# Kernel tuning notes

Hardware: AMD Instinct MI355X
Metric: run time of the kernel (lower is better)

The kernel has to match this reference:

```python
"""One inference step of a single-layer hybrid decoder (parallel pooling + retention branches merged by
sigmoid gates, then a ConvFFN-style gated MLP), with Gemma-2 sandwich RMSNorm around both sub-layers.

Inputs:
  x_prompt   (BATCH, SEQ, D_MODEL)            new sequences, positions 0..SEQ-1
  x_sample   (DEC_BATCH, DEC_SEQ, D_MODEL)    new tokens at positions PAST_LEN..PAST_LEN+DEC_SEQ-1
  state_pool (DEC_BATCH, POOL_MAX-1, D_POOL)  last 15 pooling-branch input rows
  state_ret  (DEC_BATCH, N_HEADS, DK, DV)     retention recurrent state
  state_conv (DEC_BATCH, CONV_K-1, 2*D_FF)    last 2 up-projected FFN rows
  weights    (see setup_inputs)
Outputs (tuple):
  y_prompt        (BATCH, SEQ, D_MODEL)
  y_sample        (DEC_BATCH, DEC_SEQ, D_MODEL)
  new_pool_prompt (BATCH, POOL_MAX-1, D_POOL)
  new_ret_prompt  (BATCH, N_HEADS, DK, DV)
  new_conv_prompt (BATCH, CONV_K-1, 2*D_FF)
  new_pool_sample (DEC_BATCH, POOL_MAX-1, D_POOL)
  new_ret_sample  (DEC_BATCH, N_HEADS, DK, DV)
  new_conv_sample (DEC_BATCH, CONV_K-1, 2*D_FF)
"""
import jax, jax.numpy as jnp
from jax import lax

D_MODEL = 2048
BATCH = 4
SEQ = 2048
DEPTH = 1
DEC_BATCH = 128
DEC_SEQ = 8
PAST_LEN = 16384

POOL_WINDOWS = (2, 4, 8, 16)
POOL_MAX = 16
D_POOL = D_MODEL // 2
POOL_GROUP = D_POOL // 4
POOL_OUT_GROUP = D_MODEL // 4
N_HEADS = 8
DK = 128
DV = 256
D_QK = N_HEADS * DK
D_V = N_HEADS * DV
RET_CHUNK = 128
ROPE_BASE = 10000.0
D_FF = 5632
CONV_K = 3
EPS = 1e-6

IN_SPLITS = (D_POOL, D_QK, D_QK, D_V, D_V, D_MODEL, D_MODEL)
N_IN = sum(IN_SPLITS)


def _split_points(sizes):
    pts, acc = [], 0
    for s in sizes[:-1]:
        acc += s
        pts.append(acc)
    return pts


def rmsnorm(x, g):
    x32 = x.astype(jnp.float32)
    y = x32 * lax.rsqrt(jnp.mean(x32 * x32, axis=-1, keepdims=True) + EPS)
    return (y * g.astype(jnp.float32)).astype(x.dtype)


def rotary(x, pos):
    half = DK // 2
    theta = ROPE_BASE ** (-jnp.arange(half, dtype=jnp.float32) / half)
    ang = pos.astype(jnp.float32)[:, None] * theta[None, :]
    cos = jnp.cos(ang)[None, :, None, :]
    sin = jnp.sin(ang)[None, :, None, :]
    x32 = x.astype(jnp.float32)
    x1, x2 = x32[..., :half], x32[..., half:]
    return jnp.concatenate([x1 * cos - x2 * sin, x2 * cos + x1 * sin], axis=-1)


def pool_mix(u_ext, pos, w_pool, pool_scale):
    """u_ext: (B, POOL_MAX-1+L, D_POOL) with POOL_MAX-1 preceding rows; trailing-window mean minus token."""
    P = POOL_MAX
    L = u_ext.shape[1] - (P - 1)
    u32 = u_ext.astype(jnp.float32)
    cz = jnp.concatenate([jnp.zeros_like(u32[:, :1]), jnp.cumsum(u32, axis=1)], axis=1)
    u = u32[:, P - 1:]
    outs = []
    for g, w in enumerate(POOL_WINDOWS):
        sl = slice(g * POOL_GROUP, (g + 1) * POOL_GROUP)
        wsum = cz[:, P:P + L, sl] - cz[:, P - w:P - w + L, sl]
        cnt = jnp.minimum(w, pos + 1).astype(jnp.float32)[None, :, None]
        z = wsum / cnt - u[:, :, sl]
        outs.append(jnp.einsum('bld,de->ble', z, w_pool[g].astype(jnp.float32)))
    a = jnp.concatenate(outs, axis=-1) * pool_scale.astype(jnp.float32)
    return a.astype(u_ext.dtype)


def retention(q, k, v, state0):
    """Chunkwise-recurrent retention, exact per-token causal: o_n = sum_{m<=n} gamma^(n-m) (q_n.k_m) v_m.
    q,k: (B,L,H,DK) f32, v: (B,L,H,DV) f32, state0: (B,H,DK,DV)."""
    B, L = q.shape[0], q.shape[1]
    C = RET_CHUNK if L % RET_CHUNK == 0 else L
    n = L // C
    log_g = jnp.log(1.0 - 2.0 ** (-5.0 - jnp.arange(N_HEADS, dtype=jnp.float32)))
    idx = jnp.arange(C, dtype=jnp.float32)
    rel = idx[:, None] - idx[None, :]
    dmask = jnp.where(rel >= 0, jnp.exp(jnp.maximum(rel, 0.0)[None] * log_g[:, None, None]), 0.0)
    xi = jnp.exp((idx + 1.0)[None, :] * log_g[:, None])
    zeta = jnp.exp((C - 1.0 - idx)[None, :] * log_g[:, None])
    g_c = jnp.exp(C * log_g)

    def to_chunks(t):
        d = t.shape[-1]
        return t.reshape(B, n, C, N_HEADS, d).transpose(1, 0, 3, 2, 4)

    def step(R, inp):
        qc, kc, vc = inp
        s = jnp.einsum('bhid,bhjd->bhij', qc, kc) * dmask[None]
        o = jnp.einsum('bhij,bhjv->bhiv', s, vc) + \
            jnp.einsum('bhid,bhdv->bhiv', qc, R) * xi[None, :, :, None]
        R = R * g_c[None, :, None, None] + \
            jnp.einsum('bhjd,bhjv->bhdv', kc * zeta[None, :, :, None], vc)
        return R, o

    R, o = lax.scan(step, state0.astype(jnp.float32), (to_chunks(q), to_chunks(k), to_chunks(v)))
    o = o.transpose(1, 0, 3, 2, 4).reshape(B, L, N_HEADS, DV)
    return o, R


def causal_dwconv(u_ext, conv_w, conv_b):
    L = u_ext.shape[1] - (CONV_K - 1)
    y = conv_b[None, None, :]
    for j in range(CONV_K):
        y = y + u_ext[:, j:j + L] * conv_w[j][None, None, :]
    return y


def layer(x, pos, pool_buf, ret_state, conv_buf,
          g_pre_mix, w_in, w_pool, pool_scale, gn_gain, w_out, g_post_mix,
          g_pre_ffn, w_up, conv_w, conv_b, w_down, g_post_ffn):
    B, L, _ = x.shape
    h = rmsnorm(x, g_pre_mix)
    proj = jnp.einsum('bld,dn->bln', h, w_in)
    u_pool, q, k, v, g_ret, g_a, g_r = jnp.split(proj, _split_points(IN_SPLITS), axis=-1)

    pool_ext = jnp.concatenate([pool_buf.astype(u_pool.dtype), u_pool], axis=1)
    a = pool_mix(pool_ext, pos, w_pool, pool_scale)

    q = rotary(q.reshape(B, L, N_HEADS, DK), pos)
    k = rotary(k.reshape(B, L, N_HEADS, DK), pos) * (DK ** -0.5)
    v = v.reshape(B, L, N_HEADS, DV).astype(jnp.float32)
    o, R = retention(q, k, v, ret_state)
    mu = jnp.mean(o, axis=-1, keepdims=True)
    var = jnp.mean(jnp.square(o - mu), axis=-1, keepdims=True)
    o = ((o - mu) * lax.rsqrt(var + EPS)).reshape(B, L, D_V) * gn_gain.astype(jnp.float32)
    r = (jax.nn.silu(g_ret.astype(jnp.float32)) * o).astype(x.dtype)

    m = jax.nn.sigmoid(g_a) * a + jax.nn.sigmoid(g_r) * r
    x1 = x + rmsnorm(jnp.einsum('bld,de->ble', m, w_out), g_post_mix)

    h2 = rmsnorm(x1, g_pre_ffn)
    up = jnp.einsum('bld,df->blf', h2, w_up)
    up_ext = jnp.concatenate([conv_buf.astype(up.dtype), up], axis=1)
    c = causal_dwconv(up_ext, conv_w, conv_b)
    val, gate = c[..., :D_FF], c[..., D_FF:]
    f = jnp.einsum('blf,fd->bld', jax.nn.gelu(gate, approximate=True) * val, w_down)
    y = x1 + rmsnorm(f, g_post_ffn)

    new_pool = pool_ext[:, -(POOL_MAX - 1):]
    new_conv = up_ext[:, -(CONV_K - 1):]
    return y, new_pool, R.astype(x.dtype), new_conv


def setup_inputs(seed: int = 0) -> dict:
    key = jax.random.key(seed)
    ks = jax.random.split(key, 20)
    f32 = jnp.float32
    nrm = lambda k, s: jax.random.normal(k, s, f32)
    return {
        "x_prompt": nrm(ks[0], (BATCH, SEQ, D_MODEL)),
        "x_sample": nrm(ks[1], (DEC_BATCH, DEC_SEQ, D_MODEL)),
        "state_pool": nrm(ks[2], (DEC_BATCH, POOL_MAX - 1, D_POOL)),
        "state_ret": 0.1 * nrm(ks[3], (DEC_BATCH, N_HEADS, DK, DV)),
        "state_conv": nrm(ks[4], (DEC_BATCH, CONV_K - 1, 2 * D_FF)),
        "g_pre_mix": 1.0 + 0.02 * nrm(ks[5], (D_MODEL,)),
        "w_in": nrm(ks[6], (D_MODEL, N_IN)) * D_MODEL ** -0.5,
        "w_pool": nrm(ks[7], (4, POOL_GROUP, POOL_OUT_GROUP)) * POOL_GROUP ** -0.5,
        "pool_scale": 1.0 + 0.1 * nrm(ks[8], (D_MODEL,)),
        "gn_gain": 1.0 + 0.02 * nrm(ks[9], (D_V,)),
        "w_out": nrm(ks[10], (D_MODEL, D_MODEL)) * D_MODEL ** -0.5,
        "g_post_mix": 1.0 + 0.02 * nrm(ks[11], (D_MODEL,)),
        "g_pre_ffn": 1.0 + 0.02 * nrm(ks[12], (D_MODEL,)),
        "w_up": nrm(ks[13], (D_MODEL, 2 * D_FF)) * D_MODEL ** -0.5,
        "conv_w": nrm(ks[14], (CONV_K, 2 * D_FF)) * CONV_K ** -0.5,
        "conv_b": 0.01 * nrm(ks[15], (2 * D_FF,)),
        "w_down": nrm(ks[16], (D_FF, D_MODEL)) * D_FF ** -0.5,
        "g_post_ffn": 1.0 + 0.02 * nrm(ks[17], (D_MODEL,)),
    }


def reference(x_prompt, x_sample, state_pool, state_ret, state_conv,
              g_pre_mix, w_in, w_pool, pool_scale, gn_gain, w_out, g_post_mix,
              g_pre_ffn, w_up, conv_w, conv_b, w_down, g_post_ffn):
    weights = (g_pre_mix, w_in, w_pool, pool_scale, gn_gain, w_out, g_post_mix,
               g_pre_ffn, w_up, conv_w, conv_b, w_down, g_post_ffn)
    Bp, Lp = x_prompt.shape[0], x_prompt.shape[1]
    Ls = x_sample.shape[1]
    pos_p = jnp.arange(Lp, dtype=jnp.int32)
    pos_s = PAST_LEN + jnp.arange(Ls, dtype=jnp.int32)

    yp, sp_pool, sp_ret, sp_conv = x_prompt, None, None, None
    ys, ss_pool, ss_ret, ss_conv = x_sample, None, None, None
    for _ in range(DEPTH):
        yp, sp_pool, sp_ret, sp_conv = layer(
            yp, pos_p,
            jnp.zeros((Bp, POOL_MAX - 1, D_POOL), x_prompt.dtype),
            jnp.zeros((Bp, N_HEADS, DK, DV), x_prompt.dtype),
            jnp.zeros((Bp, CONV_K - 1, 2 * D_FF), x_prompt.dtype),
            *weights)
        ys, ss_pool, ss_ret, ss_conv = layer(
            ys, pos_s, state_pool, state_ret, state_conv, *weights)
    return (yp, ys, sp_pool, sp_ret, sp_conv, ss_pool, ss_ret, ss_conv)
```

## Files before the change

kernel.hip:

```cpp
#include <hip/hip_runtime.h>
#include <cstdio>
#include <cstdint>
namespace pg8 {
#define PG8_LAS __attribute__((address_space(3)))
typedef unsigned short bf16_t;
typedef short bf16x8 __attribute__((ext_vector_type(8)));
typedef float f32x4 __attribute__((ext_vector_type(4)));
typedef unsigned u32x4 __attribute__((ext_vector_type(4)));
constexpr int BM = 256, BK = 64, HALF = 128, HTB = HALF * BK * 2  , STAGE_BYTES = 8 * HTB, NXCD = 8, WGM = 2;

__host__ __device__ __forceinline__ int lds_byte(int r, int c) { const int st = (r >> 4) * 2 + (c >> 5), rr = r & 15, cc = c & 31, ob = rr * 64 + cc * 2; return st * 1024 + (ob ^ (((ob >> 9) & 1) << 5)); }
__host__ __device__ __forceinline__ void stage_rc(int b, int& R, int& C) { const int st = b / 1024, sb = b % 1024, swz = sb ^ (((sb >> 9) & 1) << 5); R = (st >> 1) * 16 + swz / 64; C = (st & 1) * 32 + (swz % 64) / 2; }
__host__ __device__ __forceinline__ int perm32(int rho) { const int n = rho >> 4, i = rho & 15; return 8 * (i >> 2) + 4 * n + (i & 3); }

struct Unit { int pm, pn, k0, nt, np, piece, slot; };
struct Gemm { const bf16_t* A; const bf16_t* Bt; int M, N, K; };

struct StaticOrder {
    int nM, nN, nwg, G, c;
    __host__ __device__ void init(int M, int N, int G_, int c_) { nM = M / BM; nN = N / BM; nwg = nM * nN; G = G_; c = c_; }
    __host__ __device__ bool next(int i, Unit& u) const {
        const long L = (long)i * G + c; if (L >= nwg) return false;
        int wgid = (int)L;
#ifndef ORDER_NOREMAP
// ... 381 lines not shown
    bf16 *SP16, *MOB, *X1B;
};
__device__ __forceinline__ const float* xrow(const Frame& F, int m) { return m < MP ? F.xp + (size_t)m * D : F.xs + (size_t)(m - MP) * D; }

__host__ __device__ __forceinline__ int unperm_d(int p) { const int g8 = p >> 3, e = p & 7; return e < 4 ? 4 * g8 + e : 64 + 4 * g8 + (e - 4); }
__device__ __forceinline__ void p0_transpose_item(const float* W, int K, int N, bf16* WT, LAS float* scr, int item, int lane, bool permqk = false) {
    const int nblk = N / 32, kb = item / nblk, nb = item % nblk, k0 = 64 * kb, n0 = 32 * nb;
    int src = n0 + (lane & 31); if (permqk && src >= C_Q && src < C_V) src = (src & ~127) + unperm_d(src & 127);
#pragma unroll 8
    for (int i = 0; i < 32; ++i) { const int kk = 2 * i + (lane >> 5); scr[kk * 33 + (lane & 31)] = __builtin_nontemporal_load(W + (size_t)(k0 + kk) * N + src); }
    LDS_WAIT(); asm volatile("" ::: "memory");
    const int c = lane & 7;
#pragma unroll
    for (int j = 0; j < 4; ++j) { const int n = (lane >> 3) + 8 * j; const LAS float* s = scr + (8 * c) * 33 + n;
        v4u o; o.x = pk2(s[0 * 33], s[1 * 33]); o.y = pk2(s[2 * 33], s[3 * 33]); o.z = pk2(s[4 * 33], s[5 * 33]); o.w = pk2(s[6 * 33], s[7 * 33]);
        *(v4u*)(WT + (size_t)(n0 + n) * K + k0 + 8 * c) = o; }
    LDS_WAIT(); asm volatile("" ::: "memory");
}
__device__ __forceinline__ void rms_row_to_bf16(const float* xr_, const float* g, bf16* orow, int lane) {
    const f32x4* xr = (const f32x4*)xr_ + lane; const f32x4* gr = (const f32x4*)g + lane;
    f32x4 v[8]; float s = 0.f;
#pragma unroll
    for (int j = 0; j < 8; ++j) { v[j] = __builtin_nontemporal_load(xr + 64 * j); s += (v[j].x * v[j].x + v[j].y * v[j].y) + (v[j].z * v[j].z + v[j].w * v[j].w); }
    const float rs = 1.0f / sqrtf(wave_sum(s) * (1.f / D) + EPS);
    v2u* o8 = (v2u*)orow + lane;
#pragma unroll
    for (int j = 0; j < 8; ++j) { const f32x4 gg = gr[64 * j]; v2u o; o.x = pk2(v[j].x * rs * gg.x, v[j].y * rs * gg.y); o.y = pk2(v[j].z * rs * gg.z, v[j].w * rs * gg.w); o8[64 * j] = o; }
}
__device__ __forceinline__ void p0_deferred_weights(Frame& F, LAS float* scr) {
    constexpr int I_UP = (D / 64) * (FF2 / 32), I_DN = (FF / 64) * (D / 32), I_OUT = (D / 64) * (D / 32), I_PL = (256 / 64) * (512 / 32);
    constexpr int NITEMS = I_UP + I_DN + I_OUT + 4 * I_PL, CHUNK = 2, NQ = 16, PERQ = NITEMS / NQ;
    static_assert(NITEMS % NQ == 0 && PERQ % CHUNK == 0, "deferred-weight queue split");
    const int qi = blockIdx.x & (NQ - 1);
    for (;;) {
        int base = 0;
        if (F.lane == 0) base = (int)__hip_atomic_fetch_add(F.ctl + CW_QW + 64 * qi, (unsigned)CHUNK, RLX_AGENT);
        base = __builtin_amdgcn_readfirstlane(base);
        if (base >= PERQ) break;
        base += qi * PERQ;
        for (int it = base; it < base + CHUNK; ++it) {
            int r = it;
            if (r < I_UP) { p0_transpose_item(F.w_up, D, FF2, F.WUP, scr, r, F.lane); continue; } r -= I_UP;
            if (r < I_DN) { p0_transpose_item(F.w_down, FF, D, F.WDN, scr, r, F.lane); continue; } r -= I_DN;
            if (r < I_OUT) { p0_transpose_item(F.w_out, D, D, F.WOUT, scr, r, F.lane); continue; } r -= I_OUT;
            const int g = r / I_PL; r -= g * I_PL;
            p0_transpose_item(F.w_pool + (size_t)g * 256 * 512, 256, 512, F.WPOOL + (size_t)g * 512 * 256, scr, r, F.lane);
        }
    }
}
__device__ __forceinline__ void p0_prologue(Frame& F) {
    LAS float* scr = (LAS float*)(F.lds + F.wave * 16384);
    constexpr int I_IN = (D / 64) * (NIN / 32);
    for (int it = F.gw; it < I_IN; it += F.NGW) p0_transpose_item(F.w_in, D, NIN, F.WIN, scr, it, F.lane, true);
    for (int m = F.gw; m < M; m += F.NGW) rms_row_to_bf16(xrow(F, m), F.g_pre_mix, F.XN + (size_t)m * D, F.lane);
    for (int idx = blockIdx.x * 512 + F.tid; idx < 128 * 15 * 1024 / 4; idx += F.G * 512) { const f32x4 v = ((const f32x4*)F.state_pool)[idx]; ((v2u*)F.SP16)[idx] = pack4(v); }
    for (int idx = blockIdx.x * 512 + F.tid; idx < 2056 * 64; idx += F.G * 512) {
        const int row = idx >> 6, i = idx & 63; const int pos = row < 2048 ? row : 16384 + (row - 2048);
        double th = 1.0; for (int k = 0; k < i; ++k) th *= 0.8659643233600653;
        const double a = (double)pos * th;
        const double kd = rint(a * 0.6366197723675814);
        double y = fma(-kd, 1.57079632679489655800e+00, a); y = fma(-kd, 6.12323399573676603587e-17, y);
        const int k4 = ((int)kd) & 3; const double y2 = y * y;
        const double sp = y * (1.0 + y2 * (-1.0 / 6 + y2 * (1.0 / 120 + y2 * (-1.0 / 5040 + y2 * (1.0 / 362880 + y2 * (-1.0 / 39916800 + y2 * (1.0 / 6227020800.0)))))));
        const double cp = 1.0 + y2 * (-0.5 + y2 * (1.0 / 24 + y2 * (-1.0 / 720 + y2 * (1.0 / 40320 + y2 * (-1.0 / 3628800 + y2 * (1.0 / 479001600 + y2 * (-1.0 / 87178291200.0)))))));
        double sn, cs;
        if (k4 == 0) { sn = sp; cs = cp; } else if (k4 == 1) { sn = cp; cs = -sp; } else if (k4 == 2) { sn = -sp; cs = -cp; } else { sn = -cp; cs = sp; }
        F.ROPE_C[idx] = (float)cs; F.ROPE_S[idx] = (float)sn;
    }
}

constexpr float KSCALE = 0.08838834764831845f;
struct EpiProj {
    static constexpr bool PERM = true, AFTER_DRAIN = false;
    bf16* O; const float* rc; const float* rs;
    __device__ __forceinline__ void tri(f32x4 v0, f32x4 v1, const pg8::Unit& u, int ai, int bj, int m, int wr, int wc, int fr, int fq) const {
        const int row = u.pm * 256 + ai * 128 + wr * 64 + m * 16 + fr, col = u.pn * 256 + bj * 128 + wc * 32 + 8 * fq;
        if (u.pn >= 4 && u.pn < 12) {
            const int h = ((u.pn & 3) << 1) + bj;
            int prow, tl; if (row < MP) { const int t = row & 2047; prow = t; tl = t & 127; } else { tl = row & 7; prow = 2048 + tl; }
            const int g8 = 4 * wc + fq;
            const f32x4 c = *(const f32x4*)(rc + prow * 64 + 4 * g8), sn = *(const f32x4*)(rs + prow * 64 + 4 * g8);
            const float lg2 = __log2f(1.0f - __builtin_amdgcn_exp2f(-5.0f - (float)h));
            const float sc = u.pn >= 8 ? KSCALE * __builtin_amdgcn_exp2f(-lg2 * (float)tl) : __builtin_amdgcn_exp2f(lg2 * (float)tl);
            const f32x4 y1 = (v0 * c - v1 * sn) * sc, y2 = (v1 * c + v0 * sn) * sc;
            v0 = y1; v1 = y2;
        }
        v4u w4; w4.x = pk2(v0[0], v0[1]); w4.y = pk2(v0[2], v0[3]); w4.z = pk2(v1[0], v1[1]); w4.w = pk2(v1[2], v1[3]);
        *(v4u*)(O + (size_t)row * NIN + col) = w4;
    }
    __device__ __forceinline__ void operator()(const f32x4 (&acc)[2][2][4][2], const pg8::Unit& u, int wr, int wc, int fr, int fq) const {
#pragma unroll
        for (int ai = 0; ai < 2; ++ai)
#pragma unroll
            for (int m = 0; m < 4; ++m)
#pragma unroll
                for (int bj = 0; bj < 2; ++bj) tri(acc[ai][bj][m][0], acc[ai][bj][m][1], u, ai, bj, m, wr, wc, fr, fq);
    }
};

typedef short s16x4 __attribute__((ext_vector_type(4)));
__device__ __forceinline__ bf16x8 tr16x2(const LAS unsigned char* p0, const LAS unsigned char* p1) {
    const s16x4 a = __builtin_amdgcn_ds_read_tr16_b64_v4i16((LAS s16x4*)p0), b = __builtin_amdgcn_ds_read_tr16_b64_v4i16((LAS s16x4*)p1);
    return __builtin_shufflevector(a, b, 0, 1, 2, 3, 4, 5, 6, 7);
}
static_assert(DVS == 64, "chain staging below assumes 64-wide value slices");
constexpr int QI_LD = 136, VI_LD = DVS + 8;
constexpr int QI_OFF = 0, KI_OFF = 34816, VI_OFF = 69632, RT_OFF = VI_OFF + 128 * VI_LD * 2, CH_END = RT_OFF + DVS * QI_LD * 2;
// ... 210 lines not shown
        const bf16* src = F.PROJ + (size_t)(m0 - 15) * NIN + C_POOL + 256 * g;
#pragma unroll
        for (int i = 0; i < 9; ++i) { const int ci = tid + 512 * i;
            if (ci < 143 * 32) { const int rw = ci >> 5, c8 = ci & 31; v4u v = (v4u){0u, 0u, 0u, 0u}; if (!(seq0 && rw < 15)) v = *(const v4u*)(src + (size_t)rw * NIN + 8 * c8);
                *(LAS v4u*)(L + UT_OFF + (rw * Z_LD + 8 * c8) * 2) = v; } }
        __syncthreads();
        const int W = 2 << g, c8 = tid & 31, j0 = (tid >> 5) * 8;
        const LAS unsigned char* up = L + UT_OFF + ((15 + j0) * Z_LD + 8 * c8) * 2;
        float sum[8], f[8], cur[8];
#pragma unroll
        for (int e = 0; e < 8; ++e) sum[e] = 0.f;
        for (int k = 1; k < W; ++k) { unpack8(*(const LAS v4u*)(up - k * Z_LD * 2), f);
#pragma unroll
            for (int e = 0; e < 8; ++e) sum[e] += f[e]; }
        const int t0 = (m0 & 2047) + j0;
#pragma unroll
        for (int j = 0; j < 8; ++j) {
            unpack8(*(const LAS v4u*)(up + j * Z_LD * 2), cur);
#pragma unroll
            for (int e = 0; e < 8; ++e) sum[e] += cur[e];
            const int t = t0 + j; const float ic = 1.0f / (float)(W < t + 1 ? W : t + 1);
#pragma unroll
            for (int e = 0; e < 8; ++e) f[e] = sum[e] * ic - cur[e];
            *(LAS v4u*)(L + ((j0 + j) * Z_LD + 8 * c8) * 2) = pack8(f);
            unpack8(*(const LAS v4u*)(up + (j + 1 - W) * Z_LD * 2), f);
#pragma unroll
            for (int e = 0; e < 8; ++e) sum[e] -= f[e];
        }
    }
    __syncthreads();
    f32x4 sc[4];
#pragma unroll
    for (int et = 0; et < 4; ++et) sc[et] = *(const f32x4*)(F.pool_scale + 512 * g + 64 * w + 16 * et + 4 * fq);
#pragma unroll 1
    for (int rt = 0; rt < 8; ++rt) {
        bf16x8 afr[8];
#pragma unroll
        for (int kk = 0; kk < 8; ++kk) afr[kk] = *(const LAS bf16x8*)(L + ((16 * rt + fr) * Z_LD + 32 * kk + 8 * fq) * 2);
        bf16* orow = F.AP + (size_t)(m0 + 16 * rt + fr) * D + 512 * g + 64 * w + 4 * fq;
#pragma unroll
        for (int et = 0; et < 4; ++et) {
            f32x4 acc = (f32x4){0.f, 0.f, 0.f, 0.f};
#pragma unroll
            for (int kk = 0; kk < 8; ++kk) acc = MFMA16(bfr[et][kk], afr[kk], acc);
            *(v2u*)(orow + 16 * et) = pack4(acc * sc[et]);
        }
    }
}
constexpr int N_CHAIN = 4 * 8 * NS, N_POOLU = (M / 128) * 4, N_SAMP = 128 * 8, N_P2 = N_CHAIN + N_POOLU + N_SAMP;
__device__ __forceinline__ void p2_mixers(Frame& F, int rep) {
    const int mode = rep >> 4, lo = mode == 2 ? N_CHAIN : (mode == 3 ? N_CHAIN + N_POOLU : 0), hi = mode == 1 ? N_CHAIN : (mode == 2 ? N_CHAIN + N_POOLU : N_P2);
    const bool static_chain = mode == 0 && (F.G % 8) == 0 && F.G >= N_CHAIN && NS == 4;
    if (static_chain && (int)blockIdx.x < N_CHAIN) { __syncthreads(); const int c = (int)blockIdx.x, slot = c >> 3, bh = (c & 7) + 8 * (slot >> 2); chain_unit(F, bh * NS + (slot & 3)); }
    for (;;) {
        __syncthreads();
        if (F.tid == 0) F.MISC[0] = __hip_atomic_fetch_add(F.ctl + CW_Q2 + 64 * (rep & 15), 1u, RLX_AGENT);
        __syncthreads();
        const int u = (int)F.MISC[0] + (static_chain ? N_CHAIN : lo);
        if (u >= hi) break;
        if (u < N_CHAIN) chain_unit(F, u);
        else if (u < N_CHAIN + N_POOLU) pool_unit(F, u - N_CHAIN);
        else sample_unit(F, u - N_CHAIN - N_POOLU);
    }
}

__device__ __forceinline__ void ld8f(const float* p, float (&o)[8]) { const f32x4 a = *(const f32x4*)p, b = *(const f32x4*)(p + 4); o[0] = a.x; o[1] = a.y; o[2] = a.z; o[3] = a.w; o[4] = b.x; o[5] = b.y; o[6] = b.z; o[7] = b.w; }
__device__ __forceinline__ float half_sum(float v) {
#pragma unroll
    for (int o = 1; o < 32; o <<= 1) v += __shfl_xor(v, o);
    return v;
}
__device__ __forceinline__ void p3_merge(Frame& F) {
    const int lane = F.lane, hl = lane >> 5, l32 = lane & 31;
    constexpr int NIT = M * 4;
    for (int it0 = 2 * F.gw; it0 < NIT; it0 += 2 * F.NGW) {
        v4u ov[2], gv[2], av[2], rv[2], pv[2]; int cc[2]; size_t mm[2];
#pragma unroll
        for (int u = 0; u < 2; ++u) {
            const int it = it0 + u, m = it >> 2, hp = it & 3, c = (2 * hp + hl) * DVH + 8 * l32; cc[u] = c; mm[u] = (size_t)m;
            const bf16* prow = F.PROJ + (size_t)m * NIN + c;
            ov[u] = __builtin_nontemporal_load((const v4u*)(F.OB + (size_t)m * D + c)); gv[u] = __builtin_nontemporal_load((const v4u*)(prow + C_GRET)); av[u] = __builtin_nontemporal_load((const v4u*)(prow + C_GA)); rv[u] = __builtin_nontemporal_load((const v4u*)(prow + C_GR)); pv[u] = __builtin_nontemporal_load((const v4u*)(F.AP + (size_t)m * D + c));
        }
#pragma unroll
        for (int u = 0; u < 2; ++u) {
            float o[8], g[8], ga[8], gr[8], ap[8], res[8];
            unpack8(ov[u], o); unpack8(gv[u], g); unpack8(av[u], ga); unpack8(rv[u], gr); unpack8(pv[u], ap);
            const f32x4 gn0 = *(const f32x4*)(F.gn_gain + cc[u]), gn1 = *(const f32x4*)(F.gn_gain + cc[u] + 4);
            const float gn[8] = {gn0.x, gn0.y, gn0.z, gn0.w, gn1.x, gn1.y, gn1.z, gn1.w};
            float sm = 0.f;
#pragma unroll
            for (int e = 0; e < 8; ++e) sm += o[e];
            const float mean = half_sum(sm) * (1.f / 256.f);
            float sq = 0.f;
#pragma unroll
            for (int e = 0; e < 8; ++e) { o[e] -= mean; sq += o[e] * o[e]; }
            const float rstd = 1.0f / sqrtf(half_sum(sq) * (1.f / 256.f) + EPS);
#pragma unroll
            for (int e = 0; e < 8; ++e) { const float r = g[e] * sigmoidf_(g[e]) * (o[e] * rstd * gn[e]); res[e] = sigmoidf_(ga[e]) * ap[e] + sigmoidf_(gr[e]) * r; }
            *(v4u*)(F.MM + mm[u] * D + cc[u]) = pack8(res);
        }
    }
    const int gt = blockIdx.x * 512 + F.tid, NT = F.G * 512;
    for (int gi = gt; gi < (4 + 128) * 15 * 128; gi += NT) {
        const int c8 = gi & 127, rr = gi >> 7, r = rr % 15, bb = rr / 15;
        float v8[8]; float* dst;
        if (bb < 4) { unpack8(*(const v4u*)(F.PROJ + (size_t)(bb * 2048 + 2033 + r) * NIN + C_POOL + 8 * c8), v8); dst = F.out + O_POOLP + ((size_t)bb * 15 + r) * 1024 + 8 * c8; }
        else { const int b = bb - 4, e = 8 + r; dst = F.out + O_POOLS + ((size_t)b * 15 + r) * 1024 + 8 * c8;
            if (e < 15) ld8f(F.state_pool + ((size_t)b * 15 + e) * 1024 + 8 * c8, v8); else unpack8(*(const v4u*)(F.PROJ + (size_t)(MP + b * 8 + e - 15) * NIN + C_POOL + 8 * c8), v8); }
        *(f32x4*)dst = (f32x4){v8[0], v8[1], v8[2], v8[3]}; *(f32x4*)(dst + 4) = (f32x4){v8[4], v8[5], v8[6], v8[7]};
    }
}

__device__ __forceinline__ void p5_rows(Frame& F) {
    const int lane = F.lane;
    for (int m = F.gw; m < M; m += F.NGW) {
        const v4u* mo = (const v4u*)(F.MOB + (size_t)m * D) + lane; const f32x4* xr = (const f32x4*)xrow(F, m) + 2 * lane;
        const f32x4* g1 = (const f32x4*)F.g_post_mix + 2 * lane; const f32x4* g2 = (const f32x4*)F.g_pre_ffn + 2 * lane;
        v4u mv[4]; f32x4 x[4][2]; float v[4][8]; float s = 0.f;
#pragma unroll
        for (int j = 0; j < 4; ++j) { mv[j] = __builtin_nontemporal_load(mo + 64 * j); x[j][0] = __builtin_nontemporal_load(xr + 128 * j); x[j][1] = __builtin_nontemporal_load(xr + 128 * j + 1); }
#pragma unroll
        for (int j = 0; j < 4; ++j) { unpack8(mv[j], v[j]);
#pragma unroll
            for (int e = 0; e < 8; ++e) s += v[j][e] * v[j][e]; }
        const float rs = 1.0f / sqrtf(wave_sum(s) * (1.f / D) + EPS);
        float s2 = 0.f; v4u* yo = (v4u*)(F.X1B + (size_t)m * D) + lane;
#pragma unroll
        for (int j = 0; j < 4; ++j) {
            const f32x4 ga = g1[128 * j], gb = g1[128 * j + 1];
            x[j][0] = x[j][0] + (f32x4){v[j][0], v[j][1], v[j][2], v[j][3]} * rs * ga; x[j][1] = x[j][1] + (f32x4){v[j][4], v[j][5], v[j][6], v[j][7]} * rs * gb;
            { v4u o; o.x = pk2(x[j][0].x, x[j][0].y); o.y = pk2(x[j][0].z, x[j][0].w); o.z = pk2(x[j][1].x, x[j][1].y); o.w = pk2(x[j][1].z, x[j][1].w); yo[64 * j] = o; }
            s2 += (x[j][0].x * x[j][0].x + x[j][0].y * x[j][0].y) + (x[j][0].z * x[j][0].z + x[j][0].w * x[j][0].w) + (x[j][1].x * x[j][1].x + x[j][1].y * x[j][1].y) + (x[j][1].z * x[j][1].z + x[j][1].w * x[j][1].w);
        }
        const float rs2 = 1.0f / sqrtf(wave_sum(s2) * (1.f / D) + EPS);
        v4u* o8 = (v4u*)(F.XN + (size_t)m * D) + lane;
#pragma unroll
        for (int j = 0; j < 4; ++j) { const f32x4 ga = g2[128 * j], gb = g2[128 * j + 1]; const f32x4 a = x[j][0] * rs2 * ga, b2 = x[j][1] * rs2 * gb;
            v4u o; o.x = pk2(a.x, a.y); o.y = pk2(a.z, a.w); o.z = pk2(b2.x, b2.y); o.w = pk2(b2.z, b2.w); o8[64 * j] = o; }
    }
}
__device__ __forceinline__ void p9_rows(Frame& F, float* dst) {
    const int lane = F.lane;
    for (int m = F.gw; m < M; m += F.NGW) {
        const v4u* fo = (const v4u*)(F.MOB + (size_t)m * D) + lane; const v4u* yi = (const v4u*)(F.X1B + (size_t)m * D) + lane; f32x4* yo = (f32x4*)(dst + (size_t)m * D) + 2 * lane;
        const f32x4* g1 = (const f32x4*)F.g_post_ffn + 2 * lane;
        v4u mv[4]; f32x4 x[4][2]; float v[4][8]; float s = 0.f;
#pragma unroll
        for (int j = 0; j < 4; ++j) { mv[j] = __builtin_nontemporal_load(fo + 64 * j); const v4u xb = __builtin_nontemporal_load(yi + 64 * j); x[j][0] = (f32x4){bflo(xb.x), bfhi(xb.x), bflo(xb.y), bfhi(xb.y)}; x[j][1] = (f32x4){bflo(xb.z), bfhi(xb.z), bflo(xb.w), bfhi(xb.w)}; }
#pragma unroll
        for (int j = 0; j < 4; ++j) { unpack8(mv[j], v[j]);
#pragma unroll
            for (int e = 0; e < 8; ++e) s += v[j][e] * v[j][e]; }
        const float rs = 1.0f / sqrtf(wave_sum(s) * (1.f / D) + EPS);
#pragma unroll
        for (int j = 0; j < 4; ++j) { const f32x4 ga = g1[128 * j], gb = g1[128 * j + 1];
            __builtin_nontemporal_store(x[j][0] + (f32x4){v[j][0], v[j][1], v[j][2], v[j][3]} * rs * ga, yo + 128 * j); __builtin_nontemporal_store(x[j][1] + (f32x4){v[j][4], v[j][5], v[j][6], v[j][7]} * rs * gb, yo + 128 * j + 1); }
    }
}

__device__ __forceinline__ float gelu_tanh(float g) {
    const float u = (g * g) * (1.5957691216057308f * 0.044715f * 1.4426950408889634f) + (1.5957691216057308f * 1.4426950408889634f);
    return g * __builtin_amdgcn_rcpf(1.0f + __builtin_amdgcn_exp2f(-(g * u)));
}
__device__ __forceinline__ void p7_conv(Frame& F) {
    constexpr int NCG = FF / 8, NRB = M / 8, NIT = NRB * NCG;
    const int gt = blockIdx.x * 512 + F.tid, NT = F.G * 512;
    v4u rawv[10], rawg[10];
#define P7_LOAD(dv, dg, it_) do { const int rb_ = (it_) / NCG, f0_ = 8 * ((it_) - rb_ * NCG), m0_ = rb_ * 8; const bool z_ = (m0_ >= MP) || ((m0_ & 2047) == 0); \
        _Pragma("unroll") for (int r = 0; r < 10; ++r) { const int rr = (r < 2 && z_) ? 2 : r; const bf16* ur = F.UP + (size_t)(m0_ + rr - 2) * FF2; dv[r] = *(const v4u*)(ur + f0_); dg[r] = *(const v4u*)(ur + FF + f0_); } } while (0)
#pragma unroll 1
    for (int it = gt; it < NIT; it += NT) {
        const int rb = it / NCG, cg = it - rb * NCG, f0 = 8 * cg, m0 = rb * 8;
        const bool is_p = m0 < MP; const int t0 = is_p ? (m0 & 2047) : 0; const int sb = is_p ? 0 : (m0 - MP) >> 3;
        P7_LOAD(rawv, rawg, it);
        float hv[3][8], hg[3][8];
#pragma unroll
        for (int r = 0; r < 2; ++r) {
            if (t0 == 0) {
                if (is_p) {
#pragma unroll
                    for (int e = 0; e < 8; ++e) { hv[r + 1][e] = 0.f; hg[r + 1][e] = 0.f; }
                } else { const float* sc = F.state_conv + ((size_t)sb * 2 + r) * FF2; ld8f(sc + f0, hv[r + 1]); ld8f(sc + FF + f0, hg[r + 1]); }
            } else { unpack8(rawv[r], hv[r + 1]); unpack8(rawg[r], hg[r + 1]); }
        }
        float wv[3][8], wg[3][8], bv[8], bg[8];
#pragma unroll
        for (int j = 0; j < 3; ++j) { ld8f(F.conv_w + (size_t)j * FF2 + f0, wv[j]); ld8f(F.conv_w + (size_t)j * FF2 + FF + f0, wg[j]); }
        ld8f(F.conv_b + f0, bv); ld8f(F.conv_b + FF + f0, bg);
#pragma unroll
        for (int r = 0; r < 8; ++r) {
#pragma unroll
            for (int e = 0; e < 8; ++e) { hv[0][e] = hv[1][e]; hv[1][e] = hv[2][e]; hg[0][e] = hg[1][e]; hg[1][e] = hg[2][e]; }
            unpack8(rawv[r + 2], hv[2]); unpack8(rawg[r + 2], hg[2]);
            float a[8];
#pragma unroll
            for (int e = 0; e < 8; ++e) { const float val = bv[e] + wv[0][e] * hv[0][e] + wv[1][e] * hv[1][e] + wv[2][e] * hv[2][e], gate = bg[e] + wg[0][e] * hg[0][e] + wg[1][e] * hg[1][e] + wg[2][e] * hg[2][e]; a[e] = gelu_tanh(gate) * val; }
            *(v4u*)(F.ACT + (size_t)(m0 + r) * FF + f0) = pack8(a);
            if (r >= 6) {
                float* o = nullptr;
                if (is_p) { if (t0 == 2040) o = F.out + O_CONVP + ((size_t)(m0 >> 11) * 2 + (r - 6)) * FF2; } else o = F.out + O_CONVS + ((size_t)sb * 2 + (r - 6)) * FF2;
                if (o) { *(f32x4*)(o + f0) = (f32x4){hv[2][0], hv[2][1], hv[2][2], hv[2][3]}; *(f32x4*)(o + f0 + 4) = (f32x4){hv[2][4], hv[2][5], hv[2][6], hv[2][7]};
                    *(f32x4*)(o + FF + f0) = (f32x4){hg[2][0], hg[2][1], hg[2][2], hg[2][3]}; *(f32x4*)(o + FF + f0 + 4) = (f32x4){hg[2][4], hg[2][5], hg[2][6], hg[2][7]}; }
            }
        }
    }
#undef P7_LOAD
}

struct Args { const float* in[18]; float* out; unsigned char* ws; int ph_lo, ph_hi, li, pad; };
template <int LO, int HI> __global__ void __launch_bounds__(NWAVES * 64, 2) skel_fwd(Args args) {
    extern __shared__ __attribute__((aligned(16))) unsigned char lds[];
    Frame F;
    F.lds = (LAS unsigned char*)lds;
    F.MISC = (volatile LAS unsigned*)(F.lds + LDSCTL_OFF);
    F.tid = threadIdx.x; F.lane = F.tid & 63; F.wave = __builtin_amdgcn_readfirstlane(F.tid >> 6);
    F.G = gridDim.x; F.gw = blockIdx.x * NWAVES + F.wave; F.NGW = F.G * NWAVES;
    unsigned char* ws = args.ws;
    F.ctl = (unsigned*)(ws + WS_CTL);
    F.xp = args.in[0]; F.xs = args.in[1]; F.state_pool = args.in[2]; F.state_ret = args.in[3]; F.state_conv = args.in[4]; F.g_pre_mix = args.in[5]; F.w_in = args.in[6]; F.w_pool = args.in[7];
    F.pool_scale = args.in[8]; F.gn_gain = args.in[9]; F.w_out = args.in[10]; F.g_post_mix = args.in[11]; F.g_pre_ffn = args.in[12]; F.w_up = args.in[13]; F.conv_w = args.in[14]; F.conv_b = args.in[15];
    F.w_down = args.in[16]; F.g_post_ffn = args.in[17]; F.out = args.out;
    F.WIN = (bf16*)(ws + WS_WIN); F.WUP = (bf16*)(ws + WS_WUP); F.WDN = (bf16*)(ws + WS_WDN); F.WOUT = (bf16*)(ws + WS_WOUT); F.WPOOL = (bf16*)(ws + WS_WPOOL);
    F.ROPE_C = (float*)(ws + WS_ROPE); F.ROPE_S = F.ROPE_C + 2056 * 64;
    F.XN = (bf16*)(ws + WS_XN); F.PROJ = (bf16*)(ws + WS_PROJ); F.UP = (bf16*)(ws + WS_PROJ); F.MOB = (bf16*)(ws + WS_PROJ);
    F.SP16 = (bf16*)(ws + WS_SP16); F.X1B = (bf16*)(ws + WS_X1);
    F.OB = (bf16*)(ws + WS_O); F.AP = (bf16*)(ws + WS_AP); F.MM = (bf16*)(ws + WS_MM); F.ACT = (bf16*)(ws + WS_O);
    for (int u = F.tid; u < (LDS_BYTES - LDSCTL_OFF) / 4; u += NWAVES * 64) ((LAS unsigned*)(F.lds + LDSCTL_OFF))[u] = 0u;
    __syncthreads();
    XcdBarrier bar; bar.bar = F.ctl + CW_BAR; bar.x = 0; bar.st = nullptr;
    if (N_LAUNCHES == 1) bar = xcd_barrier_post(F.ctl + CW_BAR, F.MISC + 8);
#define GRID_BAR() do { if (N_LAUNCHES == 1) xcd_barrier(bar); } while (0)
#define IN(k) (LO <= (k) && (k) < HI)
#define FRESH() do { int t_ = threadIdx.x; asm volatile("" : "+v"(t_)); F.tid = t_; F.lane = t_ & 63; } while (0)
#define SEAM(k) do { if constexpr (IN(k) && IN((k) + 1)) GRID_BAR(); } while (0)

#define REPS(k)
#define DUPBAR(k)
    const int rep = args.li;
    if constexpr (IN(0)) { FRESH(); REPS(0) { p0_prologue(F); DUPBAR(0); } SEAM(0); }
    if constexpr (IN(1)) {
      REPS(1) {
        pg8::Gemm g{F.XN, F.WIN, M, NIN, D}; pg8::HybridOrder S; S.init(M, NIN, D, F.G, (int)blockIdx.x, false);
        EpiProj E{F.PROJ, F.ROPE_C, F.ROPE_S}; pg8::SplitCtx X{(float*)(ws + WS_SLAB_A), F.ctl + CW_SPLIT};
        pg8::gemm_phase<EpiProj, pg8::HybridOrder, true, PG8_SP2, 5>(F.lds, g, S, E, X);
        if (rep == 0) { FRESH(); p0_deferred_weights(F, (LAS float*)(F.lds + F.wave * 16384)); }
        DUPBAR(1);
      }
        SEAM(1);
    }
    if constexpr (IN(2)) { FRESH(); REPS(2) { p2_mixers(F, rep); DUPBAR(2); } SEAM(2); }
    if constexpr (IN(3)) { FRESH(); REPS(3) { p3_merge(F); DUPBAR(3); } SEAM(3); }
    if constexpr (IN(4)) {
      REPS(4) {
        pg8::Gemm g{F.MM, F.WOUT, M, D, D}; pg8::HybridOrder S; S.init(M, D, D, F.G, (int)blockIdx.x);
        pg8::EpiBf16<0> E{F.MOB, D}; pg8::SplitCtx X{(float*)(ws + WS_SLAB_A), F.ctl + CW_SPLIT + 4096};
        pg8::gemm_phase<pg8::EpiBf16<0>, pg8::HybridOrder, true, PG8_SP2, 8>(F.lds, g, S, E, X);
        DUPBAR(4);
      }
        SEAM(4);
// ... 81 lines not shown
```

Baseline: 1.294 ms.

## Prefetch work-queue tickets, split tail rows across wave pairs, narrow conv per-thread width

The dynamic work queue in the mixer phase now fetches the next ticket atomically before processing the current unit, hiding atomic latency. The post-mix and post-FFN RMSNorm row loops handle the tail that does not divide evenly across waves by splitting each leftover row between two waves, reducing the reduction through LDS with barriers. The depthwise conv/GELU phase processes 4 columns per thread instead of 8, doubling thread-level parallelism and cutting register pressure. The prologue RMSNorm loop is reversed in wave order to balance against the transpose work. Added barriers in tail rows and more conv iterations carry overhead.

```diff
diff --git a/kernel.hip b/kernel.hip
--- a/kernel.hip
+++ b/kernel.hip
@@ -457,7 +457,7 @@
     LAS float* scr = (LAS float*)(F.lds + F.wave * 16384);
     constexpr int I_IN = (D / 64) * (NIN / 32);
     for (int it = F.gw; it < I_IN; it += F.NGW) p0_transpose_item(F.w_in, D, NIN, F.WIN, scr, it, F.lane, true);
-    for (int m = F.gw; m < M; m += F.NGW) rms_row_to_bf16(xrow(F, m), F.g_pre_mix, F.XN + (size_t)m * D, F.lane);
+    for (int m = F.NGW - 1 - F.gw; m < M; m += F.NGW) rms_row_to_bf16(xrow(F, m), F.g_pre_mix, F.XN + (size_t)m * D, F.lane);
     for (int idx = blockIdx.x * 512 + F.tid; idx < 128 * 15 * 1024 / 4; idx += F.G * 512) { const f32x4 v = ((const f32x4*)F.state_pool)[idx]; ((v2u*)F.SP16)[idx] = pack4(v); }
     for (int idx = blockIdx.x * 512 + F.tid; idx < 2056 * 64; idx += F.G * 512) {
         const int row = idx >> 6, i = idx & 63; const int pos = row < 2048 ? row : 16384 + (row - 2048);
@@ -774,12 +774,15 @@
     const int mode = rep >> 4, lo = mode == 2 ? N_CHAIN : (mode == 3 ? N_CHAIN + N_POOLU : 0), hi = mode == 1 ? N_CHAIN : (mode == 2 ? N_CHAIN + N_POOLU : N_P2);
     const bool static_chain = mode == 0 && (F.G % 8) == 0 && F.G >= N_CHAIN && NS == 4;
     if (static_chain && (int)blockIdx.x < N_CHAIN) { __syncthreads(); const int c = (int)blockIdx.x, slot = c >> 3, bh = (c & 7) + 8 * (slot >> 2); chain_unit(F, bh * NS + (slot & 3)); }
+    unsigned nxt_ = 0;
+    if (F.tid == 0) nxt_ = __hip_atomic_fetch_add(F.ctl + CW_Q2 + 64 * (rep & 15), 1u, RLX_AGENT);
     for (;;) {
         __syncthreads();
-        if (F.tid == 0) F.MISC[0] = __hip_atomic_fetch_add(F.ctl + CW_Q2 + 64 * (rep & 15), 1u, RLX_AGENT);
+        if (F.tid == 0) F.MISC[0] = nxt_;
         __syncthreads();
         const int u = (int)F.MISC[0] + (static_chain ? N_CHAIN : lo);
         if (u >= hi) break;
+        if (F.tid == 0) nxt_ = __hip_atomic_fetch_add(F.ctl + CW_Q2 + 64 * (rep & 15), 1u, RLX_AGENT);
         if (u < N_CHAIN) chain_unit(F, u);
         else if (u < N_CHAIN + N_POOLU) pool_unit(F, u - N_CHAIN);
         else sample_unit(F, u - N_CHAIN - N_POOLU);
@@ -833,51 +836,64 @@
     }
 }
 
+__device__ __forceinline__ float pair_sum(float s, LAS float* px, int w) {
+    const float t = wave_sum(s);
+    __syncthreads(); px[w] = t; __syncthreads();
+    return t + px[w ^ 1];
+}
+template <bool HALF> __device__ __forceinline__ void p5_row(Frame& F, int m, int half) {
+    constexpr int NJ = HALF ? 2 : 4; const int jb = HALF ? 2 * half : 0, lane = F.lane;
+    LAS float* px = (LAS float*)F.lds;
+    const v4u* mo = (const v4u*)(F.MOB + (size_t)m * D) + lane + 64 * jb; const f32x4* xr = (const f32x4*)xrow(F, m) + 2 * lane + 128 * jb;
+    const f32x4* g1 = (const f32x4*)F.g_post_mix + 2 * lane + 128 * jb; const f32x4* g2 = (const f32x4*)F.g_pre_ffn + 2 * lane + 128 * jb;
+    v4u mv[NJ]; f32x4 x[NJ][2]; float v[NJ][8]; float s = 0.f;
+#pragma unroll
+    for (int j = 0; j < NJ; ++j) { mv[j] = __builtin_nontemporal_load(mo + 64 * j); x[j][0] = __builtin_nontemporal_load(xr + 128 * j); x[j][1] = __builtin_nontemporal_load(xr + 128 * j + 1); }
+#pragma unroll
+    for (int j = 0; j < NJ; ++j) { unpack8(mv[j], v[j]);
+#pragma unroll
+        for (int e = 0; e < 8; ++e) s += v[j][e] * v[j][e]; }
+    const float rs = 1.0f / sqrtf((HALF ? pair_sum(s, px, F.wave) : wave_sum(s)) * (1.f / D) + EPS);
+    float s2 = 0.f; v4u* yo = (v4u*)(F.X1B + (size_t)m * D) + lane + 64 * jb;
+#pragma unroll
+    for (int j = 0; j < NJ; ++j) {
+        const f32x4 ga = g1[128 * j], gb = g1[128 * j + 1];
+        x[j][0] = x[j][0] + (f32x4){v[j][0], v[j][1], v[j][2], v[j][3]} * rs * ga; x[j][1] = x[j][1] + (f32x4){v[j][4], v[j][5], v[j][6], v[j][7]} * rs * gb;
+        { v4u o; o.x = pk2(x[j][0].x, x[j][0].y); o.y = pk2(x[j][0].z, x[j][0].w); o.z = pk2(x[j][1].x, x[j][1].y); o.w = pk2(x[j][1].z, x[j][1].w); yo[64 * j] = o; }
+        s2 += (x[j][0].x * x[j][0].x + x[j][0].y * x[j][0].y) + (x[j][0].z * x[j][0].z + x[j][0].w * x[j][0].w) + (x[j][1].x * x[j][1].x + x[j][1].y * x[j][1].y) + (x[j][1].z * x[j][1].z + x[j][1].w * x[j][1].w);
+    }
+    const float rs2 = 1.0f / sqrtf((HALF ? pair_sum(s2, px, F.wave) : wave_sum(s2)) * (1.f / D) + EPS);
+    v4u* o8 = (v4u*)(F.XN + (size_t)m * D) + lane + 64 * jb;
+#pragma unroll
+    for (int j = 0; j < NJ; ++j) { const f32x4 ga = g2[128 * j], gb = g2[128 * j + 1]; const f32x4 a = x[j][0] * rs2 * ga, b2 = x[j][1] * rs2 * gb;
+        v4u o; o.x = pk2(a.x, a.y); o.y = pk2(a.z, a.w); o.z = pk2(b2.x, b2.y); o.w = pk2(b2.z, b2.w); o8[64 * j] = o; }
+}
 __device__ __forceinline__ void p5_rows(Frame& F) {
-    const int lane = F.lane;
-    for (int m = F.gw; m < M; m += F.NGW) {
-        const v4u* mo = (const v4u*)(F.MOB + (size_t)m * D) + lane; const f32x4* xr = (const f32x4*)xrow(F, m) + 2 * lane;
-        const f32x4* g1 = (const f32x4*)F.g_post_mix + 2 * lane; const f32x4* g2 = (const f32x4*)F.g_pre_ffn + 2 * lane;
-        v4u mv[4]; f32x4 x[4][2]; float v[4][8]; float s = 0.f;
-#pragma unroll
-        for (int j = 0; j < 4; ++j) { mv[j] = __builtin_nontemporal_load(mo + 64 * j); x[j][0] = __builtin_nontemporal_load(xr + 128 * j); x[j][1] = __builtin_nontemporal_load(xr + 128 * j + 1); }
-#pragma unroll
-        for (int j = 0; j < 4; ++j) { unpack8(mv[j], v[j]);
-#pragma unroll
-            for (int e = 0; e < 8; ++e) s += v[j][e] * v[j][e]; }
-        const float rs = 1.0f / sqrtf(wave_sum(s) * (1.f / D) + EPS);
-        float s2 = 0.f; v4u* yo = (v4u*)(F.X1B + (size_t)m * D) + lane;
-#pragma unroll
-        for (int j = 0; j < 4; ++j) {
-            const f32x4 ga = g1[128 * j], gb = g1[128 * j + 1];
-            x[j][0] = x[j][0] + (f32x4){v[j][0], v[j][1], v[j][2], v[j][3]} * rs * ga; x[j][1] = x[j][1] + (f32x4){v[j][4], v[j][5], v[j][6], v[j][7]} * rs * gb;
-            { v4u o; o.x = pk2(x[j][0].x, x[j][0].y); o.y = pk2(x[j][0].z, x[j][0].w); o.z = pk2(x[j][1].x, x[j][1].y); o.w = pk2(x[j][1].z, x[j][1].w); yo[64 * j] = o; }
-            s2 += (x[j][0].x * x[j][0].x + x[j][0].y * x[j][0].y) + (x[j][0].z * x[j][0].z + x[j][0].w * x[j][0].w) + (x[j][1].x * x[j][1].x + x[j][1].y * x[j][1].y) + (x[j][1].z * x[j][1].z + x[j][1].w * x[j][1].w);
-        }
-        const float rs2 = 1.0f / sqrtf(wave_sum(s2) * (1.f / D) + EPS);
-        v4u* o8 = (v4u*)(F.XN + (size_t)m * D) + lane;
-#pragma unroll
-        for (int j = 0; j < 4; ++j) { const f32x4 ga = g2[128 * j], gb = g2[128 * j + 1]; const f32x4 a = x[j][0] * rs2 * ga, b2 = x[j][1] * rs2 * gb;
-            v4u o; o.x = pk2(a.x, a.y); o.y = pk2(a.z, a.w); o.z = pk2(b2.x, b2.y); o.w = pk2(b2.z, b2.w); o8[64 * j] = o; }
-    }
+    const int mfull = (M / F.NGW) * F.NGW;
+    for (int m = F.gw; m < mfull; m += F.NGW) p5_row<false>(F, m, 0);
+    for (int base = mfull + 4 * (int)blockIdx.x; base < M; base += 4 * F.G) { const int m = base + (F.wave >> 1); if (m < M) p5_row<true>(F, m, F.wave & 1); else { __syncthreads(); __syncthreads(); __syncthreads(); __syncthreads(); } }
+}
+template <bool HALF> __device__ __forceinline__ void p9_row(Frame& F, int m, int half, float* dst) {
+    constexpr int NJ = HALF ? 2 : 4; const int jb = HALF ? 2 * half : 0, lane = F.lane;
+    LAS float* px = (LAS float*)F.lds;
+    const v4u* fo = (const v4u*)(F.MOB + (size_t)m * D) + lane + 64 * jb; const v4u* yi = (const v4u*)(F.X1B + (size_t)m * D) + lane + 64 * jb; f32x4* yo = (f32x4*)(dst + (size_t)m * D) + 2 * lane + 128 * jb;
+    const f32x4* g1 = (const f32x4*)F.g_post_ffn + 2 * lane + 128 * jb;
+    v4u mv[NJ]; f32x4 x[NJ][2]; float v[NJ][8]; float s = 0.f;
+#pragma unroll
+    for (int j = 0; j < NJ; ++j) { mv[j] = __builtin_nontemporal_load(fo + 64 * j); const v4u xb = __builtin_nontemporal_load(yi + 64 * j); x[j][0] = (f32x4){bflo(xb.x), bfhi(xb.x), bflo(xb.y), bfhi(xb.y)}; x[j][1] = (f32x4){bflo(xb.z), bfhi(xb.z), bflo(xb.w), bfhi(xb.w)}; }
+#pragma unroll
+    for (int j = 0; j < NJ; ++j) { unpack8(mv[j], v[j]);
+#pragma unroll
+        for (int e = 0; e < 8; ++e) s += v[j][e] * v[j][e]; }
+    const float rs = 1.0f / sqrtf((HALF ? pair_sum(s, px, F.wave) : wave_sum(s)) * (1.f / D) + EPS);
+#pragma unroll
+    for (int j = 0; j < NJ; ++j) { const f32x4 ga = g1[128 * j], gb = g1[128 * j + 1];
+        __builtin_nontemporal_store(x[j][0] + (f32x4){v[j][0], v[j][1], v[j][2], v[j][3]} * rs * ga, yo + 128 * j); __builtin_nontemporal_store(x[j][1] + (f32x4){v[j][4], v[j][5], v[j][6], v[j][7]} * rs * gb, yo + 128 * j + 1); }
 }
 __device__ __forceinline__ void p9_rows(Frame& F, float* dst) {
-    const int lane = F.lane;
-    for (int m = F.gw; m < M; m += F.NGW) {
-        const v4u* fo = (const v4u*)(F.MOB + (size_t)m * D) + lane; const v4u* yi = (const v4u*)(F.X1B + (size_t)m * D) + lane; f32x4* yo = (f32x4*)(dst + (size_t)m * D) + 2 * lane;
-        const f32x4* g1 = (const f32x4*)F.g_post_ffn + 2 * lane;
-        v4u mv[4]; f32x4 x[4][2]; float v[4][8]; float s = 0.f;
-#pragma unroll
-        for (int j = 0; j < 4; ++j) { mv[j] = __builtin_nontemporal_load(fo + 64 * j); const v4u xb = __builtin_nontemporal_load(yi + 64 * j); x[j][0] = (f32x4){bflo(xb.x), bfhi(xb.x), bflo(xb.y), bfhi(xb.y)}; x[j][1] = (f32x4){bflo(xb.z), bfhi(xb.z), bflo(xb.w), bfhi(xb.w)}; }
-#pragma unroll
-        for (int j = 0; j < 4; ++j) { unpack8(mv[j], v[j]);
-#pragma unroll
-            for (int e = 0; e < 8; ++e) s += v[j][e] * v[j][e]; }
-        const float rs = 1.0f / sqrtf(wave_sum(s) * (1.f / D) + EPS);
-#pragma unroll
-        for (int j = 0; j < 4; ++j) { const f32x4 ga = g1[128 * j], gb = g1[128 * j + 1];
-            __builtin_nontemporal_store(x[j][0] + (f32x4){v[j][0], v[j][1], v[j][2], v[j][3]} * rs * ga, yo + 128 * j); __builtin_nontemporal_store(x[j][1] + (f32x4){v[j][4], v[j][5], v[j][6], v[j][7]} * rs * gb, yo + 128 * j + 1); }
-    }
+    const int mfull = (M / F.NGW) * F.NGW;
+    for (int m = F.gw; m < mfull; m += F.NGW) p9_row<false>(F, m, 0, dst);
+    for (int base = mfull + 4 * (int)blockIdx.x; base < M; base += 4 * F.G) { const int m = base + (F.wave >> 1); if (m < M) p9_row<true>(F, m, F.wave & 1, dst); else { __syncthreads(); __syncthreads(); } }
 }
 
 __device__ __forceinline__ float gelu_tanh(float g) {
@@ -885,48 +901,42 @@
     return g * __builtin_amdgcn_rcpf(1.0f + __builtin_amdgcn_exp2f(-(g * u)));
 }
 __device__ __forceinline__ void p7_conv(Frame& F) {
-    constexpr int NCG = FF / 8, NRB = M / 8, NIT = NRB * NCG;
+    constexpr int NCG = FF / 4, NRB = M / 8, NIT = NRB * NCG;
     const int gt = blockIdx.x * 512 + F.tid, NT = F.G * 512;
-    v4u rawv[10], rawg[10];
-#define P7_LOAD(dv, dg, it_) do { const int rb_ = (it_) / NCG, f0_ = 8 * ((it_) - rb_ * NCG), m0_ = rb_ * 8; const bool z_ = (m0_ >= MP) || ((m0_ & 2047) == 0); \
-        _Pragma("unroll") for (int r = 0; r < 10; ++r) { const int rr = (r < 2 && z_) ? 2 : r; const bf16* ur = F.UP + (size_t)(m0_ + rr - 2) * FF2; dv[r] = *(const v4u*)(ur + f0_); dg[r] = *(const v4u*)(ur + FF + f0_); } } while (0)
 #pragma unroll 1
     for (int it = gt; it < NIT; it += NT) {
-        const int rb = it / NCG, cg = it - rb * NCG, f0 = 8 * cg, m0 = rb * 8;
+        const int rb = it / NCG, cg = it - rb * NCG, f0 = 4 * cg, m0 = rb * 8;
         const bool is_p = m0 < MP; const int t0 = is_p ? (m0 & 2047) : 0; const int sb = is_p ? 0 : (m0 - MP) >> 3;
-        P7_LOAD(rawv, rawg, it);
-        float hv[3][8], hg[3][8];
+        const bf16* ub = F.UP + (size_t)m0 * FF2 + f0;
+        v2u av[10], ag[10];
+#pragma unroll
+        for (int r = 0; r < 10; ++r) { const int rr = (r < 2 && t0 == 0) ? 2 : r; av[r] = *(const v2u*)(ub + (size_t)(rr - 2) * FF2); ag[r] = *(const v2u*)(ub + (size_t)(rr - 2) * FF2 + FF); }
+        f32x4 wv[3], wg[3];
+#pragma unroll
+        for (int j = 0; j < 3; ++j) { wv[j] = *(const f32x4*)(F.conv_w + (size_t)j * FF2 + f0); wg[j] = *(const f32x4*)(F.conv_w + (size_t)j * FF2 + FF + f0); }
+        const f32x4 cbv = *(const f32x4*)(F.conv_b + f0), cbg = *(const f32x4*)(F.conv_b + FF + f0);
+        f32x4 hv[3], hg[3];
 #pragma unroll
         for (int r = 0; r < 2; ++r) {
-            if (t0 == 0) {
-                if (is_p) {
-#pragma unroll
-                    for (int e = 0; e < 8; ++e) { hv[r + 1][e] = 0.f; hg[r + 1][e] = 0.f; }
-                } else { const float* sc = F.state_conv + ((size_t)sb * 2 + r) * FF2; ld8f(sc + f0, hv[r + 1]); ld8f(sc + FF + f0, hg[r + 1]); }
-            } else { unpack8(rawv[r], hv[r + 1]); unpack8(rawg[r], hg[r + 1]); }
-        }
-        float wv[3][8], wg[3][8], bv[8], bg[8];
-#pragma unroll
-        for (int j = 0; j < 3; ++j) { ld8f(F.conv_w + (size_t)j * FF2 + f0, wv[j]); ld8f(F.conv_w + (size_t)j * FF2 + FF + f0, wg[j]); }
-        ld8f(F.conv_b + f0, bv); ld8f(F.conv_b + FF + f0, bg);
+            if (!is_p) { const float* sc = F.state_conv + ((size_t)sb * 2 + r) * FF2 + f0; hv[r + 1] = *(const f32x4*)sc; hg[r + 1] = *(const f32x4*)(sc + FF); }
+            else if (t0 == 0) { hv[r + 1] = (f32x4){0.f, 0.f, 0.f, 0.f}; hg[r + 1] = hv[r + 1]; }
+            else { hv[r + 1] = (f32x4){bflo(av[r].x), bfhi(av[r].x), bflo(av[r].y), bfhi(av[r].y)}; hg[r + 1] = (f32x4){bflo(ag[r].x), bfhi(ag[r].x), bflo(ag[r].y), bfhi(ag[r].y)}; }
+        }
 #pragma unroll
         for (int r = 0; r < 8; ++r) {
-#pragma unroll
-            for (int e = 0; e < 8; ++e) { hv[0][e] = hv[1][e]; hv[1][e] = hv[2][e]; hg[0][e] = hg[1][e]; hg[1][e] = hg[2][e]; }
-            unpack8(rawv[r + 2], hv[2]); unpack8(rawg[r + 2], hg[2]);
-            float a[8];
-#pragma unroll
-            for (int e = 0; e < 8; ++e) { const float val = bv[e] + wv[0][e] * hv[0][e] + wv[1][e] * hv[1][e] + wv[2][e] * hv[2][e], gate = bg[e] + wg[0][e] * hg[0][e] + wg[1][e] * hg[1][e] + wg[2][e] * hg[2][e]; a[e] = gelu_tanh(gate) * val; }
-            *(v4u*)(F.ACT + (size_t)(m0 + r) * FF + f0) = pack8(a);
+            const v2u rv = av[r + 2], rg = ag[r + 2];
+            hv[0] = hv[1]; hv[1] = hv[2]; hg[0] = hg[1]; hg[1] = hg[2];
+            hv[2] = (f32x4){bflo(rv.x), bfhi(rv.x), bflo(rv.y), bfhi(rv.y)}; hg[2] = (f32x4){bflo(rg.x), bfhi(rg.x), bflo(rg.y), bfhi(rg.y)};
+            const f32x4 val = cbv + wv[0] * hv[0] + wv[1] * hv[1] + wv[2] * hv[2], gate = cbg + wg[0] * hg[0] + wg[1] * hg[1] + wg[2] * hg[2];
+            f32x4 a; a.x = gelu_tanh(gate.x) * val.x; a.y = gelu_tanh(gate.y) * val.y; a.z = gelu_tanh(gate.z) * val.z; a.w = gelu_tanh(gate.w) * val.w;
+            *(v2u*)(F.ACT + (size_t)(m0 + r) * FF + f0) = pack4(a);
             if (r >= 6) {
                 float* o = nullptr;
                 if (is_p) { if (t0 == 2040) o = F.out + O_CONVP + ((size_t)(m0 >> 11) * 2 + (r - 6)) * FF2; } else o = F.out + O_CONVS + ((size_t)sb * 2 + (r - 6)) * FF2;
-                if (o) { *(f32x4*)(o + f0) = (f32x4){hv[2][0], hv[2][1], hv[2][2], hv[2][3]}; *(f32x4*)(o + f0 + 4) = (f32x4){hv[2][4], hv[2][5], hv[2][6], hv[2][7]};
-                    *(f32x4*)(o + FF + f0) = (f32x4){hg[2][0], hg[2][1], hg[2][2], hg[2][3]}; *(f32x4*)(o + FF + f0 + 4) = (f32x4){hg[2][4], hg[2][5], hg[2][6], hg[2][7]}; }
+                if (o) { *(f32x4*)(o + f0) = hv[2]; *(f32x4*)(o + FF + f0) = hg[2]; }
             }
         }
     }
-#undef P7_LOAD
 }
 
 struct Args { const float* in[18]; float* out; unsigned char* ws; int ph_lo, ph_hi, li, pad; };
```

Result: no change. 1.282 ms (median of 2 runs) (-0.9%).
